# Performance work log

Hardware: AMD Instinct MI355X
Metric: run time of the kernel (lower is better)

## Reference

```python
import math
import jax
import jax.numpy as jnp
from jax import lax

D_MODEL = 1024
BATCH = 16
SEQ = 4096
DEPTH = 1
DEC_BATCH = 16
DEC_SEQ = 2048

N_META = 16
D_FF = 2816
EPS = 1e-6
H_A = 8
DH_A = 64
DV_A = 2 * DH_A
Q_BLOCK = 128
N_BUCKETS = 32
MAX_DISTANCE = 128
H_R = 16
N_R = 64
C_R = H_R * N_R
R_W = 64
R_A = 64
R_G = 128
LNX_EPS = 64e-5
ATT_QK = H_A * 2 * DH_A
ATT_V = H_A * DV_A
ATT_COLS = 2 * ATT_QK + ATT_V
RW_SIZES = (C_R, C_R, C_R, R_W, R_W, R_A, R_A, R_G)
RW_COLS = sum(RW_SIZES)
GATE_COLS = 2 * D_MODEL
N_IN = ATT_COLS + RW_COLS + GATE_COLS


def _split(x, sizes):
    cuts, acc = [], 0
    for s in sizes[:-1]:
        acc += s
        cuts.append(acc)
    return jnp.split(x, cuts, axis=-1)


def _rmsnorm(x, g):
    xf = x.astype(jnp.float32)
    y = xf * lax.rsqrt(jnp.mean(xf * xf, axis=-1, keepdims=True) + EPS)
    return (y * g.astype(jnp.float32)).astype(x.dtype)


def _swiglu(x, w_gate, w_up, w_down):
    return (jax.nn.silu(x @ w_gate) * (x @ w_up)) @ w_down


def _rel_bucket(rel):
    nb = N_BUCKETS // 2
    max_exact = nb // 2
    n = jnp.abs(rel)
    nf = jnp.maximum(n, 1).astype(jnp.float32)
    large = max_exact + (jnp.log(nf / max_exact) / math.log(MAX_DISTANCE / max_exact) * (nb - max_exact)).astype(jnp.int32)
    large = jnp.minimum(large, nb - 1)
    return (rel > 0).astype(jnp.int32) * nb + jnp.where(n < max_exact, n, large)


def _diff_attention(q, k, v, lam, rel_bias):
    B, L = q.shape[0], q.shape[1]
    n_blk = -(-L // Q_BLOCK)
    Lp = n_blk * Q_BLOCK
    qb = jnp.pad(q, ((0, 0), (0, Lp - L), (0, 0), (0, 0), (0, 0)))
    qb = jnp.moveaxis(qb.reshape(B, n_blk, Q_BLOCK, H_A, 2, DH_A), 1, 0)
    k1, k2 = k[..., 0, :], k[..., 1, :]
    k_pos = jnp.arange(L, dtype=jnp.int32)
    scale = DH_A ** -0.5
    table = rel_bias.astype(jnp.float32)

    def block(args):
        q_blk, start = args
        q_pos = start + jnp.arange(Q_BLOCK, dtype=jnp.int32)
        bias = jnp.transpose(table[_rel_bucket(k_pos[None, :] - q_pos[:, None])], (2, 0, 1))
        s1 = jnp.einsum('bqhd,bkhd->bhqk', q_blk[..., 0, :], k1) * scale + bias
        s2 = jnp.einsum('bqhd,bkhd->bhqk', q_blk[..., 1, :], k2) * scale + bias
        p = jax.nn.softmax(s1, axis=-1) - lam * jax.nn.softmax(s2, axis=-1)
        return jnp.einsum('bhqk,bkhd->bqhd', p, v)

    starts = jnp.arange(n_blk, dtype=jnp.int32) * Q_BLOCK
    out = lax.map(block, (qb, starts))
    return jnp.moveaxis(out, 0, 1).reshape(B, Lp, H_A, DV_A)[:, :L]


def _diff_attn_branch(p, l, P):
    B, L = p.shape[0], p.shape[1]
    q, k, v = _split(p.astype(jnp.float32), (ATT_QK, ATT_QK, ATT_V))
    q = q.reshape(B, L, H_A, 2, DH_A)
    k = k.reshape(B, L, H_A, 2, DH_A)
    v = v.reshape(B, L, H_A, DV_A)
    lam_init = 0.8 - 0.6 * math.exp(-0.3 * l)
    lam = (jnp.exp(jnp.sum(P['attn_lambda_q1'][l].astype(jnp.float32) * P['attn_lambda_k1'][l]))
           - jnp.exp(jnp.sum(P['attn_lambda_q2'][l].astype(jnp.float32) * P['attn_lambda_k2'][l])) + lam_init)
    o = _diff_attention(q, k, v, lam, P['rel_bias'])
    o = _rmsnorm(o, P['attn_subln'][l]) * (1.0 - lam_init)
    return o.reshape(B, L, ATT_V) @ P['w_attn_branch'][l]


def _centred_shift_mix(p, mu_prev, mu_next):
    prev = jnp.pad(p, ((0, 0), (1, 0), (0, 0)))[:, :-1]
    nxt = jnp.pad(p, ((0, 0), (0, 1), (0, 0)))[:, 1:]
    return p + mu_prev * (prev - p) + mu_next * (nxt - p)


def _wkv7_scan(r, w, k, v, a, b, reverse):
    def step(S, inp):
        r_t, w_t, k_t, v_t, a_t, b_t = inp
        sa = jnp.einsum('bhvk,bhk->bhv', S, a_t)
        S = S * w_t[:, :, None, :] + sa[..., None] * b_t[:, :, None, :] + v_t[..., None] * k_t[:, :, None, :]
        return S, jnp.einsum('bhvk,bhk->bhv', S, r_t)

    xs = tuple(jnp.moveaxis(t, 1, 0) for t in (r, w, k, v, a, b))
    S0 = jnp.zeros((r.shape[0], H_R, N_R, N_R), jnp.float32)
    _, ys = lax.scan(step, S0, xs, reverse=reverse)
    return jnp.moveaxis(ys, 0, 1)


def _rwkv7_direction(rh, vh, k, kk, wd, ad, w0, w2, a0, a2, k_a, r_k, reverse):
    B, L = k.shape[0], k.shape[1]
    logw = -jax.nn.softplus(-(w0 + jnp.tanh(wd) @ w2)) - 0.5
    decay = jnp.exp(-jnp.exp(logw)).reshape(B, L, H_R, N_R)
    a = jax.nn.sigmoid(a0 + ad @ a2)
    kd = (k * (1.0 + (a - 1.0) * k_a)).reshape(B, L, H_R, N_R)
    ah = a.reshape(B, L, H_R, N_R)
    y = _wkv7_scan(rh, decay, kd, vh, -kk, kk * ah, reverse)
    bonus = jnp.sum(rh * kd * r_k, axis=-1, keepdims=True) * vh
    return y, bonus


def _rwkv7_branch(p, l, P):
    B, L = p.shape[0], p.shape[1]
    p = _centred_shift_mix(p.astype(jnp.float32), P['rw_mu_prev'][l], P['rw_mu_next'][l])
    r, k, v, wd_f, wd_b, ad_f, ad_b, gd = _split(p, RW_SIZES)
    g = jax.nn.sigmoid(gd) @ P['rw_g2'][l]
    kk = (k * P['rw_k_k'][l]).reshape(B, L, H_R, N_R)
    kk = kk / jnp.maximum(jnp.sqrt(jnp.sum(kk * kk, axis=-1, keepdims=True)), 1e-12)
    rh = r.reshape(B, L, H_R, N_R)
    vh = v.reshape(B, L, H_R, N_R)
    y_f, bonus_f = _rwkv7_direction(rh, vh, k, kk, wd_f, ad_f, P['rw_w0'][l, 0], P['rw_w2'][l, 0],
                                    P['rw_a0'][l, 0], P['rw_a2'][l, 0], P['rw_k_a'][l], P['rw_r_k'][l], False)
    y_b, bonus_b = _rwkv7_direction(rh, vh, k, kk, wd_b, ad_b, P['rw_w0'][l, 1], P['rw_w2'][l, 1],
                                    P['rw_a0'][l, 1], P['rw_a2'][l, 1], P['rw_k_a'][l], P['rw_r_k'][l], True)
    y = y_f + y_b
    mu = jnp.mean(y, axis=-1, keepdims=True)
    var = jnp.mean(jnp.square(y - mu), axis=-1, keepdims=True)
    y = ((y - mu) * lax.rsqrt(var + LNX_EPS)).reshape(B, L, C_R) * P['rw_lnx_w'][l] + P['rw_lnx_b'][l]
    y = y + (bonus_f + bonus_b).reshape(B, L, C_R)
    return (y * g) @ P['w_rw_branch'][l]


def _layer(x, l, P):
    dt = x.dtype
    h = x + (0.5 * _swiglu(_rmsnorm(x, P['ffn1_norm'][l]), P['ffn1_w_gate'][l], P['ffn1_w_up'][l], P['ffn1_w_down'][l])).astype(dt)
    u = _rmsnorm(h, P['mix_norm'][l])
    p_att, p_rw, p_gate = _split(u @ P['w_in'][l], (ATT_COLS, RW_COLS, GATE_COLS))
    y_att = _diff_attn_branch(p_att, l, P)
    y_rw = _rwkv7_branch(p_rw, l, P)
    g_att, g_rw = jnp.split(jax.nn.sigmoid(p_gate.astype(jnp.float32)), 2, axis=-1)
    merged = g_att * y_att + g_rw * y_rw
    h = h + (merged @ P['w_out'][l]).astype(dt)
    h = h + (0.5 * _swiglu(_rmsnorm(h, P['ffn2_norm'][l]), P['ffn2_w_gate'][l], P['ffn2_w_up'][l], P['ffn2_w_down'][l])).astype(dt)
    return h


def _encode(x, P):
    B = x.shape[0]
    meta = jnp.broadcast_to(P['meta_tokens'].astype(x.dtype)[None], (B, N_META, D_MODEL))
    h = jnp.concatenate([meta, x], axis=1)
    for l in range(DEPTH):
        h = _layer(h, l, P)
    return _rmsnorm(h, P['final_norm'])[:, N_META:]


def setup_inputs(seed: int = 0) -> dict:
    key = jax.random.key(seed)
    ks = iter(jax.random.split(key, 48))
    f32 = jnp.float32

    def nrm(shape, scale):
        return jax.random.normal(next(ks), shape, f32) * scale

    def gain(shape):
        return 1.0 + nrm(shape, 0.02)

    def unif(shape, lo, hi):
        return jax.random.uniform(next(ks), shape, f32, lo, hi)

    return {
        'x_prompt': nrm((BATCH, SEQ, D_MODEL), 1.0),
        'x_sample': nrm((DEC_BATCH, DEC_SEQ, D_MODEL), 1.0),
        'meta_tokens': nrm((N_META, D_MODEL), 1.0),
        'rel_bias': nrm((N_BUCKETS, H_A), 0.5),
        'ffn1_norm': gain((DEPTH, D_MODEL)),
        'ffn1_w_gate': nrm((DEPTH, D_MODEL, D_FF), D_MODEL ** -0.5),
        'ffn1_w_up': nrm((DEPTH, D_MODEL, D_FF), D_MODEL ** -0.5),
        'ffn1_w_down': nrm((DEPTH, D_FF, D_MODEL), D_FF ** -0.5),
        'mix_norm': gain((DEPTH, D_MODEL)),
        'w_in': nrm((DEPTH, D_MODEL, N_IN), D_MODEL ** -0.5),
        'attn_lambda_q1': nrm((DEPTH, DH_A), 0.1),
        'attn_lambda_k1': nrm((DEPTH, DH_A), 0.1),
        'attn_lambda_q2': nrm((DEPTH, DH_A), 0.1),
        'attn_lambda_k2': nrm((DEPTH, DH_A), 0.1),
        'attn_subln': gain((DEPTH, DV_A)),
        'w_attn_branch': nrm((DEPTH, ATT_V, D_MODEL), ATT_V ** -0.5),
        'rw_mu_prev': unif((DEPTH, RW_COLS), 0.0, 0.5),
        'rw_mu_next': unif((DEPTH, RW_COLS), 0.0, 0.5),
        'rw_w0': unif((DEPTH, 2, C_R), -6.0, -1.0),
        'rw_w2': nrm((DEPTH, 2, R_W, C_R), 0.5 * R_W ** -0.5),
        'rw_a0': nrm((DEPTH, 2, C_R), 0.5),
        'rw_a2': nrm((DEPTH, 2, R_A, C_R), 0.5 * R_A ** -0.5),
        'rw_g2': nrm((DEPTH, R_G, C_R), R_G ** -0.5),
        'rw_k_k': 0.85 + nrm((DEPTH, C_R), 0.02),
        'rw_k_a': gain((DEPTH, C_R)),
        'rw_r_k': nrm((DEPTH, H_R, N_R), 0.1),
        'rw_lnx_w': gain((DEPTH, C_R)),
        'rw_lnx_b': nrm((DEPTH, C_R), 0.02),
        'w_rw_branch': nrm((DEPTH, C_R, D_MODEL), C_R ** -0.5),
# ... rest of the reference not shown
```

## Files before the change

### kernel.hip

```cpp
#include <hip/hip_runtime.h>
#include <hip/hip_cooperative_groups.h>
#include <stdint.h>
#include <string.h>
#include <stdio.h>
namespace cg = cooperative_groups;

typedef unsigned short u16;
typedef short bf16x8 __attribute__((ext_vector_type(8)));
typedef float f32x16 __attribute__((ext_vector_type(16)));
typedef float f32x4 __attribute__((ext_vector_type(4)));
typedef float f32x2 __attribute__((ext_vector_type(2)));
typedef unsigned u32x4 __attribute__((ext_vector_type(4)));
typedef unsigned u32x2 __attribute__((ext_vector_type(2)));
typedef __bf16 bf16x2_t __attribute__((ext_vector_type(2)));
typedef _Float16 f16x2_t __attribute__((ext_vector_type(2)));

#define NIN 8576
#define FFD 2816
#define EPSN 1e-6f
#define LOG2E 1.4426950408889634f
#define NGROUPS 6
#define PH_PER_G 13
#define NMETA_PH 4
#define NPHASES (1 + NMETA_PH + NGROUPS * PH_PER_G)
// ... 231 lines not shown
__device__ __forceinline__ void glds16(const void* gsrc, unsigned lds_dst) {
  unsigned keep;
  asm volatile("s_mov_b32 %0, m0\n\ts_mov_b32 m0, %2\n\ts_nop 0\n\tglobal_load_lds_dwordx4 %1, off\n\ts_mov_b32 m0, %0" : "=&s"(keep) : "v"(gsrc), "s"(lds_dst) : "memory");
}
struct GemmCtx {
  const u16* ap[2];
  const u16* wp[2];
  int wro[2], wsw[2], aro[2], asw[2];
  unsigned lds0;
  int tid, h;
};
__device__ __forceinline__ void g_init(GemmCtx& c, char* lds) {
  const int tid = ltid(), lane = tid & 63, wave = tid >> 6;
  const int wn = wave & 1, wt = wave >> 1, l32 = lane & 31;
  c.tid = tid; c.h = lane >> 5;
#pragma unroll
  for (int b = 0; b < 2; ++b) {
    const int wr = wn * 64 + b * 32 + l32, ar = wt * 64 + b * 32 + l32;
    c.wro[b] = wr * 64; c.wsw[b] = (wr >> 2) & 3;
    c.aro[b] = 8192 + ar * 64; c.asw[b] = (ar >> 2) & 3;
  }
  c.lds0 = __builtin_amdgcn_readfirstlane((unsigned)(uintptr_t)(LAS char*)lds + wave * 1024);
}
__device__ __forceinline__ void g_tile(GemmCtx& c, const u16* __restrict__ A, int lda, int M, int m0, const u16* __restrict__ W, int ldw, int n0) {
#pragma unroll
  for (int i = 0; i < 2; ++i) {
    const int q = c.tid + 256 * i, row = q >> 2, ch = (q & 3) ^ ((row >> 2) & 3);
    int ar = m0 + row; ar = ar < M ? ar : M - 1;
    c.ap[i] = A + (size_t)ar * lda + ch * 8;
    c.wp[i] = W + (size_t)(n0 + row) * ldw + ch * 8;
  }
}
__device__ __forceinline__ void g_stage(const GemmCtx& c, int kt) {
  const unsigned sb = c.lds0 + (kt & 3) * 16384;
#pragma unroll
  for (int i = 0; i < 2; ++i) {
    glds16(c.wp[i] + kt * 32, sb + i * 4096);
    glds16(c.ap[i] + kt * 32, sb + 8192 + i * 4096);
  }
}
__device__ __forceinline__ void g_prologue(const GemmCtx& c, int nk) {
#pragma unroll
  for (int s = 0; s < 3; ++s)
    if (s < nk) g_stage(c, s);
}
struct Frags { bf16x8 w[2][2], a[2][2]; };
__device__ __forceinline__ void g_read(Frags& f, const GemmCtx& c, int kt, const char* lds) {
  const char* st = lds + (kt & 3) * 16384;
#pragma unroll
  for (int ks = 0; ks < 2; ++ks)
#pragma unroll
    for (int b = 0; b < 2; ++b) {
      f.w[ks][b] = *(const bf16x8*)(st + c.wro[b] + (((ks * 2 + c.h) ^ c.wsw[b]) << 4));
      f.a[ks][b] = *(const bf16x8*)(st + c.aro[b] + (((ks * 2 + c.h) ^ c.asw[b]) << 4));
    }
}
__device__ __forceinline__ void g_mma(f32x16 (&acc)[2][2], const Frags& f) {
#pragma unroll
  for (int ks = 0; ks < 2; ++ks)
#pragma unroll
    for (int nb = 0; nb < 2; ++nb)
#pragma unroll
      for (int tb = 0; tb < 2; ++tb)
        acc[nb][tb] = __builtin_amdgcn_mfma_f32_32x32x16_bf16(f.w[ks][nb], f.a[ks][tb], acc[nb][tb], 0, 0, 0);
}
__device__ __forceinline__ void g_wait(int ks_needed, int issued_hi, bool drain_all) {
  const int allowed = issued_hi - ks_needed;
  if (drain_all || allowed <= 0) asm volatile("s_waitcnt vmcnt(0) lgkmcnt(0)" ::: "memory");
  else if (allowed == 1) asm volatile("s_waitcnt vmcnt(4) lgkmcnt(0)" ::: "memory");
  else asm volatile("s_waitcnt vmcnt(8) lgkmcnt(0)" ::: "memory");
  __builtin_amdgcn_s_barrier();
}
__device__ __forceinline__ void g_main(f32x16 (&acc)[2][2], const GemmCtx& c, int nk, char* lds) {
  Frags f0, f1;
  g_wait(0, nk - 1 < 2 ? nk - 1 : 2, true);
  if (3 < nk) g_stage(c, 3);
  g_read(f0, c, 0, lds);
  for (int kt = 0; kt < nk; kt += 2) {
    {
      const int hi = (kt + 3 < nk - 1) ? kt + 3 : nk - 1;
      g_wait(kt + 1, hi, false);
      if (kt + 4 < nk) g_stage(c, kt + 4);
      g_read(f1, c, kt + 1, lds);
      g_mma(acc, f0);
    }
    if (kt + 2 < nk) {
      const int hi = (kt + 4 < nk - 1) ? kt + 4 : nk - 1;
      g_wait(kt + 2, hi, false);
      if (kt + 5 < nk) g_stage(c, kt + 5);
      g_read(f0, c, kt + 2, lds);
    }
    g_mma(acc, f1);
  }
}
__device__ __forceinline__ void gemm_kloop(f32x16 (&acc)[2][2], const u16* __restrict__ A, int lda, int M, int m0,
                                           const u16* __restrict__ W, int ldw, int n0, int K, char* lds) {
  GemmCtx c;
  g_init(c, lds);
  g_tile(c, A, lda, M, m0, W, ldw, n0);
  asm volatile("s_waitcnt vmcnt(0)" ::: "memory");
  __builtin_amdgcn_s_barrier();
  g_prologue(c, K >> 5);
  g_main(acc, c, K >> 5, lds);
}

__device__ __forceinline__ void zero_acc(f32x16 (&acc)[2][2]) {
#pragma unroll
  for (int a = 0; a < 2; ++a)
#pragma unroll
    for (int b = 0; b < 2; ++b)
#pragma unroll
      for (int r = 0; r < 16; ++r) acc[a][b][r] = 0.f;
}

template <class F>
__device__ __forceinline__ void gemm_phase(const u16* A, int lda, int M, const u16* W, int K, int N, char* lds, int* ctr, F&& epi) {
  const int nN = N >> 7, nM = (M + 127) >> 7, nt = nN * nM, nk = K >> 5;
  const int xcd = (int)xb_xcc_id() & 7;
  const int tq = nt >> 3, trm = nt & 7;
  const int tstart = xcd < trm ? xcd * (tq + 1) : trm * (tq + 1) + (xcd - trm) * tq;
  const int tcnt = tq + (xcd < trm ? 1 : 0);
  auto decode = [&](int off, int& tm, int& tn) {
    const int id = tstart + off, nig = 8 * nN, grp = id / nig, fm = grp * 8;
    const int gsz = (nM - fm) < 8 ? (nM - fm) : 8, idl = id - grp * nig;
    tm = fm + idl % gsz; tn = idl / gsz;
  };
  GemmCtx c;
  g_init(c, lds);
  const int wave = c.tid >> 6;
  volatile int* bw = (volatile int*)(lds + 65536);
  int* myctr = ctr + xcd;
  int par = 0;
  if (c.tid == 0) bw[2] = atomicAdd(myctr, 1);
  asm volatile("s_waitcnt vmcnt(0) lgkmcnt(0)" ::: "memory");
  __builtin_amdgcn_s_barrier();
  int off = bw[2];
  int tm = 0, tn = 0;
  if (off < tcnt) { decode(off, tm, tn); g_tile(c, A, lda, M, tm * 128, W, K, tn * 128); g_prologue(c, nk); }
  while (off < tcnt) {
    f32x16 acc[2][2];
    zero_acc(acc);
    g_main(acc, c, nk, lds);
    const int ctm = tm, ctn = tn;
    par ^= 1;
    if (c.tid == 0) bw[2 + par] = atomicAdd(myctr, 1);
    asm volatile("s_waitcnt lgkmcnt(0)" ::: "memory");
    __builtin_amdgcn_s_barrier();
    off = bw[2 + par];
    if (off < tcnt) { decode(off, tm, tn); g_tile(c, A, lda, M, tm * 128, W, K, tn * 128); g_prologue(c, nk); }
    epi(acc, ctn * 128 + (wave & 1) * 64, ctm * 128 + (wave >> 1) * 64);
  }
}

__device__ __forceinline__ void epi_swiglu(const f32x16 (&acc)[2][2], int nbase, int tbase, int M, const float* ss, u16* ACT) {
  const int lane = ltid() & 63, l32 = lane & 31, h = lane >> 5;
  const int cb = (nbase >> 6) * 32;
#pragma unroll
  for (int tb = 0; tb < 2; ++tb) {
    const int tok = tbase + tb * 32 + l32;
    if (tok < M) {
      const float rs = rsqrtf(ss[tok] * (1.f / 1024.f) + EPSN);
      u16* dst = ACT + (size_t)tok * FFD + cb + 4 * h;
#pragma unroll
      for (int i = 0; i < 4; ++i) {
        float o[4];
#pragma unroll
        for (int j = 0; j < 4; ++j) {
          const float g = acc[0][tb][4 * i + j] * rs, u = acc[1][tb][4 * i + j] * rs;
          o[j] = g * sigm(g) * u;
        }
        *(u32x2*)(dst + 8 * i) = (u32x2){pk_bf16(o[0], o[1]), pk_bf16(o[2], o[3])};
      }
    }
  }
}

template <int MODE>
__device__ __forceinline__ void epi_resid(const f32x16 (&acc)[2][2], int nbase, int tbase, CP& p, const Grp& G) {
  const int lane = ltid() & 63, l32 = lane & 31, h = lane >> 5;
  const float scale = MODE == 1 ? 1.f : 0.5f;
  float* ssout = MODE == 0 ? p.ss1 : (MODE == 1 ? p.ss2 : p.ss3);
#pragma unroll
  for (int tb = 0; tb < 2; ++tb) {
    const int tok = tbase + tb * 32 + l32;
    const bool valid = tok < G.Mx;
    float sq = 0.f;
    if (valid) {
      float* hp = p.H + (size_t)tok * 1024;
      u16* hb = p.HB + (size_t)tok * 1024;
      const float* rp = G.x + (size_t)tok * 1024;
#pragma unroll
      for (int nb = 0; nb < 2; ++nb)
#pragma unroll
        for (int i = 0; i < 4; ++i) {
          const int n = nbase + nb * 32 + 8 * i + 4 * h;
          f32x4 r;
          if (MODE == 0) r = *(const f32x4*)(rp + n);
          else { const u32x2 rb = *(const u32x2*)(hb + n); r = (f32x4){bf_lo(rb.x), bf_hi(rb.x), bf_lo(rb.y), bf_hi(rb.y)}; }
          f32x4 v;
          v.x = r.x + scale * acc[nb][tb][4 * i + 0];
          v.y = r.y + scale * acc[nb][tb][4 * i + 1];
          v.z = r.z + scale * acc[nb][tb][4 * i + 2];
          v.w = r.w + scale * acc[nb][tb][4 * i + 3];
          sq += v.x * v.x + v.y * v.y + v.z * v.z + v.w * v.w;
          if (MODE == 2) *(f32x4*)(hp + n) = v;
          else *(u32x2*)(hb + n) = (u32x2){pk_bf16(v.x, v.y), pk_bf16(v.z, v.w)};
        }
    }
    sq += __shfl_xor(sq, 32);
    if (valid && h == 0) atomicAdd(ssout + tok, sq);
  }
}

__device__ void phase_mix(CP& p, const Grp& G) {
  const int total = G.M * 432;
  for (int idx = blockIdx.x * 256 + ltid(); idx < total; idx += gridDim.x * 256) {
    const int row = idx / 432, ch = idx - row * 432;
    int s, t;
    if (row < G.Mx) { s = row >> G.lgS; t = 16 + (row & (G.S - 1)); } else { s = (row - G.Mx) >> 4; t = (row - G.Mx) & 15; }
    const int col = ch * 8;
    const u16* pc = p.P + (size_t)row * NIN + 3072 + col;
    const u32x4 c = *(const u32x4*)pc;
    u32x4 pv = {0, 0, 0, 0}, nx = {0, 0, 0, 0};
    if (t > 0) pv = *(const u32x4*)(p.P + (size_t)rowof(G, s, t - 1) * NIN + 3072 + col);
    if (t < G.L - 1) nx = *(const u32x4*)(p.P + (size_t)rowof(G, s, t + 1) * NIN + 3072 + col);
    const f32x4 mp0 = *(const f32x4*)(p.mu_prev + col), mp1 = *(const f32x4*)(p.mu_prev + col + 4);
    const f32x4 mn0 = *(const f32x4*)(p.mu_next + col), mn1 = *(const f32x4*)(p.mu_next + col + 4);
    float o[8];
#pragma unroll
    for (int e = 0; e < 4; ++e) {
      const float c0 = bf_lo(c[e]), c1 = bf_hi(c[e]);
      const float mpa = e < 2 ? mp0[2 * e] : mp1[2 * e - 4], mpb = e < 2 ? mp0[2 * e + 1] : mp1[2 * e - 3];
      const float mna = e < 2 ? mn0[2 * e] : mn1[2 * e - 4], mnb = e < 2 ? mn0[2 * e + 1] : mn1[2 * e - 3];
      o[2 * e] = c0 + mpa * (bf_lo(pv[e]) - c0) + mna * (bf_lo(nx[e]) - c0);
      o[2 * e + 1] = c1 + mpb * (bf_hi(pv[e]) - c1) + mnb * (bf_hi(nx[e]) - c1);
    }
    if (col < 3072) {
      const int sec = col >> 10, ci = col & 1023, head = ci >> 6, c0 = ci & 63;
      const size_t ro = ((size_t)row * 16 + head) * 192 + sec * 64 + c0;
      const u32x4 pk = (u32x4){pk_f16(o[0], o[1]), pk_f16(o[2], o[3]), pk_f16(o[4], o[5]), pk_f16(o[6], o[7])};
      *(u32x4*)(p.RKV + ro) = pk;
      if (sec == 1) { *(u32x4*)(p.DIR0 + ro) = pk; *(u32x4*)(p.DIR1 + ro) = pk; }
    } else {
      const int fc = col - 3072;
      if (fc < 128) {
#pragma unroll
        for (int e = 0; e < 8; ++e) o[e] = 1.f - 2.f / (1.f + __expf(2.f * o[e]));
      } else if (fc >= 256) {
#pragma unroll
        for (int e = 0; e < 8; ++e) o[e] = sigm(o[e]);
      }
      *(u32x4*)(p.F + (size_t)row * 384 + fc) = (u32x4){pk_bf16(o[0], o[1]), pk_bf16(o[2], o[3]), pk_bf16(o[4], o[5]), pk_bf16(o[6], o[7])};
    }
  }
}

__device__ __forceinline__ void epi_decay(const f32x16 (&acc)[2][2], int nbase, int tbase, int M, const float* w0, u16* DIR) {
  const int lane = ltid() & 63, l32 = lane & 31, h = lane >> 5;
  const int head = nbase >> 6;
#pragma unroll
  for (int tb = 0; tb < 2; ++tb) {
    const int tok = tbase + tb * 32 + l32;
    if (tok < M) {
      u16* dst = DIR + ((size_t)tok * 16 + head) * 192;
#pragma unroll
      for (int nb = 0; nb < 2; ++nb)
#pragma unroll
        for (int i = 0; i < 4; ++i) {
          const int c = nb * 32 + 8 * i + 4 * h;
          const f32x4 w = *(const f32x4*)(w0 + nbase + c);
          float o[4];
#pragma unroll
          for (int j = 0; j < 4; ++j) o[j] = 0.6065306597126334f * sigm(w[j] + acc[nb][tb][4 * i + j]);
          *(u32x2*)(dst + c) = (u32x2){pk_f16(o[0], o[1]), pk_f16(o[2], o[3])};
        }
    }
  }
}

__device__ __forceinline__ void epi_adir(const f32x16 (&acc)[2][2], int nbase, int tbase, int M, CP& p, int dir) {
  const int lane = ltid() & 63, l32 = lane & 31, h = lane >> 5;
  const int head = nbase >> 6;
  u16* DIR = dir ? p.DIR1 : p.DIR0;
  const float* a0 = p.rw_a0 + dir * 1024;
#pragma unroll
  for (int tb = 0; tb < 2; ++tb) {
    const int tok = tbase + tb * 32 + l32;
    const bool valid = tok < M;
    const int tk = valid ? tok : M - 1;
    const size_t rec = ((size_t)tk * 16 + head) * 192;
    float nsq = 0.f;
#pragma unroll
    for (int nb = 0; nb < 2; ++nb)
#pragma unroll
      for (int i = 0; i < 4; ++i) {
        const int c = nb * 32 + 8 * i + 4 * h;
        const u32x2 kr = *(const u32x2*)(DIR + rec + 64 + c);
        const f32x4 kkw = *(const f32x4*)(p.k_k + nbase + c);
        const float q0 = h_lo(kr.x) * kkw[0], q1 = h_hi(kr.x) * kkw[1], q2 = h_lo(kr.y) * kkw[2], q3 = h_hi(kr.y) * kkw[3];
        nsq += q0 * q0 + q1 * q1 + q2 * q2 + q3 * q3;
      }
    nsq += __shfl_xor(nsq, 32);
    const float inv = 1.f / fmaxf(sqrtf(nsq), 1e-12f);
    if (valid) {
#pragma unroll
      for (int nb = 0; nb < 2; ++nb)
// ... 263 lines not shown
        for (int e = 0; e < 4; ++e) w[e] = pk_bf16(sacc[8 * s2 + 2 * e], sacc[8 * s2 + 2 * e + 1]);
        pf[s2] = __builtin_bit_cast(bf16x8, w);
      }
      __builtin_amdgcn_sched_barrier(0);
#pragma unroll
      for (int s2 = 0; s2 < 2; ++s2)
#pragma unroll
        for (int mb = 0; mb < 4; ++mb)
          O[mb] = __builtin_amdgcn_mfma_f32_32x32x16_bf16(vf[mb][s2], pf[s2], O[mb], 0, 0, 0);
    }
    const float lt = lrun + __shfl_xor(lrun, 32);
    if (br == 0) {
      const float i1 = 1.f / lt;
#pragma unroll
      for (int mb = 0; mb < 4; ++mb)
#pragma unroll
        for (int i = 0; i < 4; ++i)
          if (q < L) *(u32x2*)(odst + mb * 32 + 8 * i + 4 * h) = (u32x2){pk_bf16(O[mb][4 * i] * i1, O[mb][4 * i + 1] * i1), pk_bf16(O[mb][4 * i + 2] * i1, O[mb][4 * i + 3] * i1)};
    } else {
      const float i2 = lam / lt;
      float ssq = 0.f;
#pragma unroll
      for (int mb = 0; mb < 4; ++mb)
#pragma unroll
        for (int i = 0; i < 4; ++i) {
          u32x2 w = {0, 0};
          if (q < L) w = *(const u32x2*)(odst + mb * 32 + 8 * i + 4 * h);
          const float o0 = bf_lo(w.x) - O[mb][4 * i] * i2, o1v = bf_hi(w.x) - O[mb][4 * i + 1] * i2, o2 = bf_lo(w.y) - O[mb][4 * i + 2] * i2, o3 = bf_hi(w.y) - O[mb][4 * i + 3] * i2;
          O[mb][4 * i] = o0; O[mb][4 * i + 1] = o1v; O[mb][4 * i + 2] = o2; O[mb][4 * i + 3] = o3;
          ssq += o0 * o0 + o1v * o1v + o2 * o2 + o3 * o3;
        }
      ssq += __shfl_xor(ssq, 32);
      const float rn = rsqrtf(ssq * (1.f / 128.f) + EPSN) * 0.8f;
      if (q < L) {
#pragma unroll
        for (int mb = 0; mb < 4; ++mb)
#pragma unroll
          for (int i = 0; i < 4; ++i) {
            const int dv = mb * 32 + 8 * i + 4 * h;
            const f32x4 g = *(const f32x4*)(p.subln + dv);
            *(u32x2*)(odst + dv) = (u32x2){pk_bf16(O[mb][4 * i] * rn * g.x, O[mb][4 * i + 1] * rn * g.y),
                                           pk_bf16(O[mb][4 * i + 2] * rn * g.z, O[mb][4 * i + 3] * rn * g.w)};
          }
      }
    }
  }
}

__device__ void phase_mixer(CP& p, const Grp& G, int g, char* lds) {
  if (G.nseq == 4) { for (int t = blockIdx.x; t < 256; t += gridDim.x) scan_task<8>(p, G, t, lds); }
  else { for (int t = blockIdx.x; t < 256; t += gridDim.x) scan_task<4>(p, G, t, lds); }
  const int nqb = G.S >> 7;
  const int natt = G.nseq * 8 * nqb;
  const float lam = p.lam[0];
  int* shw = (int*)(lds + 65536 - 16);
  while (true) {
    __syncthreads();
    if (ltid() == 0) *shw = atomicAdd(p.cnt + g, 1);
    __syncthreads();
    const int t = *shw;
    if (t >= natt) break;
    const int qb = t % nqb, r = t / nqb, hd = r & 7, s = r >> 3;
    attn_tile(p, G, s, hd, qb, lds, lam);
  }
}

__device__ void phase_post(CP& p, const Grp& G) {
  const int lane = ltid() & 63;
  const int nw = gridDim.x * 4;
  const int c0 = lane * 16, head = lane >> 2, hc = (lane & 3) * 16;
  for (int row = blockIdx.x * 4 + (ltid() >> 6); row < G.Mx; row += nw) {
    float y[16];
    {
      const u32x4 a0 = *(const u32x4*)(p.Y0 + (size_t)row * 1024 + c0), a1 = *(const u32x4*)(p.Y0 + (size_t)row * 1024 + c0 + 8);
      const u32x4 b0 = *(const u32x4*)(p.Y1 + (size_t)row * 1024 + c0), b1 = *(const u32x4*)(p.Y1 + (size_t)row * 1024 + c0 + 8);
#pragma unroll
      for (int e = 0; e < 4; ++e) {
        y[2 * e] = bf_lo(a0[e]) + bf_lo(b0[e]); y[2 * e + 1] = bf_hi(a0[e]) + bf_hi(b0[e]);
        y[8 + 2 * e] = bf_lo(a1[e]) + bf_lo(b1[e]); y[8 + 2 * e + 1] = bf_hi(a1[e]) + bf_hi(b1[e]);
      }
    }
    float s1 = 0.f;
#pragma unroll
    for (int e = 0; e < 16; ++e) s1 += y[e];
    s1 = reduce4(s1);
    const float mu = s1 * (1.f / 64.f);
    float s2 = 0.f;
#pragma unroll
    for (int e = 0; e < 16; ++e) { const float d = y[e] - mu; s2 += d * d; }
    s2 = reduce4(s2);
    const float rstd = rsqrtf(s2 * (1.f / 64.f) + 64e-5f);
    const size_t rec = ((size_t)row * 16 + head) * 192 + hc;
    float rr[16], vv[16], kd[16];
    {
      const u32x4 r0 = *(const u32x4*)(p.RKV + rec), r1 = *(const u32x4*)(p.RKV + rec + 8);
      const u32x4 v0 = *(const u32x4*)(p.RKV + rec + 128), v1 = *(const u32x4*)(p.RKV + rec + 136);
      const u32x4 f0 = *(const u32x4*)(p.DIR0 + rec + 64), f1 = *(const u32x4*)(p.DIR0 + rec + 72);
      const u32x4 g0 = *(const u32x4*)(p.DIR1 + rec + 64), g1 = *(const u32x4*)(p.DIR1 + rec + 72);
#pragma unroll
      for (int e = 0; e < 4; ++e) {
        rr[2 * e] = h_lo(r0[e]); rr[2 * e + 1] = h_hi(r0[e]); rr[8 + 2 * e] = h_lo(r1[e]); rr[8 + 2 * e + 1] = h_hi(r1[e]);
        vv[2 * e] = h_lo(v0[e]); vv[2 * e + 1] = h_hi(v0[e]); vv[8 + 2 * e] = h_lo(v1[e]); vv[8 + 2 * e + 1] = h_hi(v1[e]);
        kd[2 * e] = h_lo(f0[e]) + h_lo(g0[e]); kd[2 * e + 1] = h_hi(f0[e]) + h_hi(g0[e]);
        kd[8 + 2 * e] = h_lo(f1[e]) + h_lo(g1[e]); kd[8 + 2 * e + 1] = h_hi(f1[e]) + h_hi(g1[e]);
      }
    }
    float bs = 0.f;
#pragma unroll
    for (int e = 0; e < 16; ++e) bs += rr[e] * kd[e] * p.r_k[c0 + e];
    bs = reduce4(bs);
    const u32x4 g0 = *(const u32x4*)(p.G + (size_t)row * 1024 + c0), g1 = *(const u32x4*)(p.G + (size_t)row * 1024 + c0 + 8);
    float o[16];
#pragma unroll
    for (int e = 0; e < 16; ++e) {
      const unsigned gw = e < 8 ? g0[e >> 1] : g1[(e - 8) >> 1];
      const float gg = (e & 1) ? bf_hi(gw) : bf_lo(gw);
      o[e] = ((y[e] - mu) * rstd * p.lnx_w[c0 + e] + p.lnx_b[c0 + e] + bs * vv[e]) * gg;
    }
    u16* dst = (u16*)p.H + (size_t)row * 1024 + c0;
    *(u32x4*)dst = (u32x4){pk_bf16(o[0], o[1]), pk_bf16(o[2], o[3]), pk_bf16(o[4], o[5]), pk_bf16(o[6], o[7])};
    *(u32x4*)(dst + 8) = (u32x4){pk_bf16(o[8], o[9]), pk_bf16(o[10], o[11]), pk_bf16(o[12], o[13]), pk_bf16(o[14], o[15])};
  }
}

__device__ void phase_final(CP& p, const Grp& G) {
  const int lane = ltid() & 63;
  const int nw = gridDim.x * 4;
  for (int row = blockIdx.x * 4 + (ltid() >> 6); row < G.Mx; row += nw) {
    const float rs = rsqrtf(p.ss3[row] * (1.f / 1024.f) + EPSN);
    const float* hp = p.H + (size_t)row * 1024;
    float* op = G.out + (size_t)row * 1024;
#pragma unroll
    for (int i = 0; i < 4; ++i) {
      const f32x4 v = *(const f32x4*)(hp + i * 256 + lane * 4);
      const f32x4 g = *(const f32x4*)(p.final_norm + i * 256 + lane * 4);
      *(f32x4*)(op + i * 256 + lane * 4) = (f32x4){v.x * rs * g.x, v.y * rs * g.y, v.z * rs * g.z, v.w * rs * g.w};
    }
  }
}

__device__ void run_phase(CP& p, int ph, char* lds) {
  int* gctr = p.cnt + 64 + ph * 64;
  if (ph == 0) { phase_prep(p, lds); return; }
  int g, k;
  if (ph <= NMETA_PH) { g = -1; k = ph - 1; }
  else { g = (ph - 1 - NMETA_PH) / PH_PER_G; k = (ph - 1 - NMETA_PH) - g * PH_PER_G; }
  const Grp G = get_grp(p, g);
  const int Mall = G.M;
  const int M = G.Mx;
  u16* Pout = G.meta ? p.PM : p.P;
  switch (k) {
    case 0: phase_rows(p, G); break;
    case 1:
      gemm_phase(p.HB, 1024, M, p.W1A, 1024, 2 * FFD, lds, gctr, [&](const f32x16 (&acc)[2][2], int nb, int tb) { epi_swiglu(acc, nb, tb, M, p.ss0, p.ACT); });
      break;
    case 2:
      gemm_phase(p.ACT, FFD, M, p.WD1, FFD, 1024, lds, gctr, [&](const f32x16 (&acc)[2][2], int nb, int tb) { epi_resid<0>(acc, nb, tb, p, G); });
      break;
    case 3:
      gemm_phase(p.HB, 1024, M, p.WIN, 1024, NIN, lds, gctr, [&](const f32x16 (&acc)[2][2], int nbase, int tbase) {
        const int lane = ltid() & 63, l32 = lane & 31, h = lane >> 5;
#pragma unroll
        for (int tb = 0; tb < 2; ++tb) {
          const int tok = tbase + tb * 32 + l32;
          if (tok < M) {
            const float rs = rsqrtf(p.ss1[tok] * (1.f / 1024.f) + EPSN);
            if (!G.meta && nbase >= 2048 && nbase < 3072) {
              const int s = tok >> G.lgS, t = 16 + (tok & (G.S - 1));
              const int Lp = (G.L + 31) & ~31;
              const int pos = (t & ~12) | ((t & 4) << 1) | ((t & 8) >> 1);
              u16* vt = p.VT + ((size_t)(s * 1024 + (nbase - 2048)) * Lp) + pos;
#pragma unroll
              for (int nb = 0; nb < 2; ++nb)
#pragma unroll
                for (int r = 0; r < 16; ++r) {
                  const int dvl = nb * 32 + 8 * (r >> 2) + 4 * h + (r & 3);
                  vt[(size_t)dvl * Lp] = bf16_1(acc[nb][tb][r] * rs);
                }
            } else {
              u16* dst = Pout + (size_t)tok * NIN + nbase + 4 * h;
#pragma unroll
              for (int nb = 0; nb < 2; ++nb)
#pragma unroll
                for (int i = 0; i < 4; ++i)
                  *(u32x2*)(dst + nb * 32 + 8 * i) = (u32x2){pk_bf16(acc[nb][tb][4 * i] * rs, acc[nb][tb][4 * i + 1] * rs),
                                                             pk_bf16(acc[nb][tb][4 * i + 2] * rs, acc[nb][tb][4 * i + 3] * rs)};
            }
          }
        }
      });
      break;
    case 4: phase_mix(p, G); break;
    case 5:
      gemm_phase(p.F, 384, Mall, p.W2F, 64, 1024, lds, gctr, [&](const f32x16 (&acc)[2][2], int nb, int tb) { epi_decay(acc, nb, tb, Mall, p.rw_w0, p.DIR0); });
      gemm_phase(p.F + 64, 384, Mall, p.W2B, 64, 1024, lds, gctr + 8, [&](const f32x16 (&acc)[2][2], int nb, int tb) { epi_decay(acc, nb, tb, Mall, p.rw_w0 + 1024, p.DIR1); });
      gemm_phase(p.F + 128, 384, Mall, p.A2F, 64, 1024, lds, gctr + 16, [&](const f32x16 (&acc)[2][2], int nb, int tb) { epi_adir(acc, nb, tb, Mall, p, 0); });
      gemm_phase(p.F + 192, 384, Mall, p.A2B, 64, 1024, lds, gctr + 24, [&](const f32x16 (&acc)[2][2], int nb, int tb) { epi_adir(acc, nb, tb, Mall, p, 1); });
      gemm_phase(p.F + 256, 384, Mall, p.G2T, 128, 1024, lds, gctr + 32, [&](const f32x16 (&acc)[2][2], int nbase, int tbase) {
        const int lane = ltid() & 63, l32 = lane & 31, h = lane >> 5;
#pragma unroll
        for (int tb = 0; tb < 2; ++tb) {
          const int tok = tbase + tb * 32 + l32;
          if (tok < Mall) {
            u16* dst = p.G + (size_t)tok * 1024 + nbase + 4 * h;
#pragma unroll
            for (int nb = 0; nb < 2; ++nb)
#pragma unroll
              for (int i = 0; i < 4; ++i)
                *(u32x2*)(dst + nb * 32 + 8 * i) = (u32x2){pk_bf16(acc[nb][tb][4 * i], acc[nb][tb][4 * i + 1]), pk_bf16(acc[nb][tb][4 * i + 2], acc[nb][tb][4 * i + 3])};
          }
        }
      });
      break;
    case 6: phase_mixer(p, G, g, lds); break;
    case 7: phase_post(p, G); break;
    case 8: {
      const int nN = 8, nM = (M + 127) >> 7, nt = nN * nM;
      const int wave = ltid() >> 6;
      const int lane = ltid() & 63, l32 = lane & 31, h = lane >> 5;
      const int xcd = blockIdx.x & 7, g8 = gridDim.x >> 3;
      const int tq = nt >> 3, trm = nt & 7;
      const int tstart = xcd < trm ? xcd * (tq + 1) : trm * (tq + 1) + (xcd - trm) * tq;
      const int tcnt = tq + (xcd < trm ? 1 : 0);
      for (int off = blockIdx.x >> 3; off < tcnt; off += g8) {
        const int id = tstart + off, nig = 8 * nN, grp = id / nig, fm = grp * 8;
        const int gsz = (nM - fm) < 8 ? (nM - fm) : 8, idl = id - grp * nig;
        const int tm = fm + idl % gsz, tn = idl / gsz;
        const int nbase = tn * 128 + (wave & 1) * 64, tbase = tm * 128 + (wave >> 1) * 64;
#pragma unroll 1
        for (int pass = 0; pass < 2; ++pass) {
          f32x16 acc[2][2];
          zero_acc(acc);
          gemm_kloop(acc, pass ? (const u16*)p.H : p.O, 1024, M, tm * 128, pass ? p.WRW : p.WATT, 1024, tn * 128, 1024, lds);
#pragma unroll
          for (int tb = 0; tb < 2; ++tb) {
            const int tok = tbase + tb * 32 + l32;
            if (tok < M) {
              const u16* gp = p.P + (size_t)tok * NIN + 6528 + pass * 1024 + nbase + 4 * h;
              u16* dst = p.MERGED + (size_t)tok * 1024 + nbase + 4 * h;
#pragma unroll
              for (int nb = 0; nb < 2; ++nb)
#pragma unroll
                for (int i = 0; i < 4; ++i) {
                  const u32x2 ga = *(const u32x2*)(gp + nb * 32 + 8 * i);
                  float o0 = sigm(bf_lo(ga.x)) * acc[nb][tb][4 * i];
                  float o1 = sigm(bf_hi(ga.x)) * acc[nb][tb][4 * i + 1];
                  float o2 = sigm(bf_lo(ga.y)) * acc[nb][tb][4 * i + 2];
                  float o3 = sigm(bf_hi(ga.y)) * acc[nb][tb][4 * i + 3];
                  if (pass) {
                    const u32x2 pv = *(const u32x2*)(dst + nb * 32 + 8 * i);
                    o0 += bf_lo(pv.x); o1 += bf_hi(pv.x); o2 += bf_lo(pv.y); o3 += bf_hi(pv.y);
                  }
                  *(u32x2*)(dst + nb * 32 + 8 * i) = (u32x2){pk_bf16(o0, o1), pk_bf16(o2, o3)};
                }
            }
          }
        }
      }
    } break;
    case 9:
      gemm_phase(p.MERGED, 1024, M, p.WOUT, 1024, 1024, lds, gctr, [&](const f32x16 (&acc)[2][2], int nb, int tb) { epi_resid<1>(acc, nb, tb, p, G); });
      break;
    case 10:
      gemm_phase(p.HB, 1024, M, p.W2A, 1024, 2 * FFD, lds, gctr, [&](const f32x16 (&acc)[2][2], int nb, int tb) { epi_swiglu(acc, nb, tb, M, p.ss2, p.ACT); });
      break;
    case 11:
      gemm_phase(p.ACT, FFD, M, p.WD2, FFD, 1024, lds, gctr, [&](const f32x16 (&acc)[2][2], int nb, int tb) { epi_resid<2>(acc, nb, tb, p, G); });
      break;
    case 12: phase_final(p, G); break;
  }
}

__global__ void __launch_bounds__(256, 2) mega(Params p, int ph_lo, int ph_hi, int coop) {
  __shared__ __attribute__((aligned(16))) char lds[65536 + 16];
  uint4& xb_words = *(uint4*)(lds + 65536);
  CP* pp = (CP*)__builtin_amdgcn_kernarg_segment_ptr();
  asm volatile("" : "+s"(pp));
  if (threadIdx.x == 0) xb_words = make_uint4(0u, 0u, 0u, 0u);
  __syncthreads();
  const XcdBarrier xb = xcd_barrier_post(pp->bar, (volatile LAS unsigned*)&xb_words);
  for (int ph = ph_lo; ph < ph_hi; ++ph) {
    run_phase(*pp, ph, lds);
    if (coop && ph + 1 < ph_hi) {
      if (ph == 0) cg::this_grid().sync();
      else xcd_barrier(xb);
    }
  }
}

extern "C" void kernel_launch(void* const* d_in, const int* in_sizes, int n_in, void* d_out, int out_size, void* d_ws,
                              size_t ws_size, hipStream_t stream) {
  Params p;
  memset(&p, 0, sizeof(p));
  const float** f = (const float**)&p;
  for (int i = 0; i < 35; ++i) f[i] = (const float*)d_in[i];
  p.out = (float*)d_out;
  char* w = (char*)d_ws;
  size_t off = 0;
  auto alloc = [&](size_t bytes) { char* r = w + off; off += (bytes + 255) & ~(size_t)255; return r; };
  p.W1A = (u16*)alloc((size_t)2 * FFD * 1024 * 2);
  p.WD1 = (u16*)alloc((size_t)1024 * FFD * 2);
  p.WIN = (u16*)alloc((size_t)NIN * 1024 * 2);
  p.WATT = (u16*)alloc((size_t)1024 * 1024 * 2);
  p.WRW = (u16*)alloc((size_t)1024 * 1024 * 2);
  p.WOUT = (u16*)alloc((size_t)1024 * 1024 * 2);
  p.W2A = (u16*)alloc((size_t)2 * FFD * 1024 * 2);
  p.WD2 = (u16*)alloc((size_t)1024 * FFD * 2);
  p.W2F = (u16*)alloc((size_t)1024 * 64 * 2);
  p.W2B = (u16*)alloc((size_t)1024 * 64 * 2);
  p.A2F = (u16*)alloc((size_t)1024 * 64 * 2);
  p.A2B = (u16*)alloc((size_t)1024 * 64 * 2);
  p.G2T = (u16*)alloc((size_t)1024 * 128 * 2);
  p.lut = (float*)alloc(8 * 512 * 4);
  p.cnt = (int*)alloc((64 + NPHASES * 64) * 4);
  p.lam = (float*)alloc(256);
  p.bar = (unsigned*)alloc(XCD_BAR_WORDS * 4);
  const size_t R = MAXROWS;
  p.H = (float*)alloc(R * 1024 * 4);
  p.HB = (u16*)alloc(R * 1024 * 2);
  p.ACT = (u16*)alloc(R * FFD * 2);
  p.Y0 = p.ACT;
  p.Y1 = p.ACT + R * 1024;
  p.F = p.ACT + R * 2048;
  p.P = (u16*)alloc(R * NIN * 2);
  p.RKV = (u16*)alloc(R * 16 * 192 * 2);
  p.DIR0 = (u16*)alloc(R * 16 * 192 * 2);
  p.DIR1 = (u16*)alloc(R * 16 * 192 * 2);
  p.G = (u16*)alloc(R * 1024 * 2);
  p.O = (u16*)alloc(R * 1024 * 2);
  p.MERGED = (u16*)alloc(R * 1024 * 2);
  p.VT = (u16*)alloc((size_t)8 * 8 * 128 * 2080 * 2);
  p.PM = (u16*)alloc((size_t)16 * NIN * 2);
  p.ss0 = (float*)alloc(R * 4);
  p.ss1 = (float*)alloc(R * 4);
  p.ss2 = (float*)alloc(R * 4);
  p.ss3 = (float*)alloc(R * 4);
  if (off > ws_size) { fprintf(stderr, "workspace too small: need %zu have %zu\n", off, ws_size); return; }
  static int grid_blocks = 0;
  if (!grid_blocks) {
    int dev = 0, cus = 0, per_cu = 0;
    hipGetDevice(&dev);
    hipDeviceGetAttribute(&cus, hipDeviceAttributeMultiprocessorCount, dev);
    hipOccupancyMaxActiveBlocksPerMultiprocessor(&per_cu, mega, 256, 0);
    per_cu = 2;
    grid_blocks = cus * per_cu;
  }
  hipMemsetAsync(p.bar, 0, XCD_BAR_WORDS * 4, stream);
  hipMemsetAsync(p.cnt, 0, (64 + NPHASES * 64) * 4, stream);
  int ph_lo = 0, ph_hi = NPHASES, coop = 1;
  void* args[] = {&p, &ph_lo, &ph_hi, &coop};
  hipError_t e = hipLaunchCooperativeKernel((void*)mega, dim3(grid_blocks), dim3(256), args, 0, stream);
  if (e != hipSuccess) fprintf(stderr, "cooperative launch failed: %s (grid %d)\n", hipGetErrorString(e), grid_blocks);
}
```

Before: 18.71 ms.

## Use 256x128 GEMM tiles with double accumulators for all projection phases

New measurement: 17.74 ms. 5.1% less time.

```diff
diff --git a/kernel.hip b/kernel.hip
--- a/kernel.hip
+++ b/kernel.hip
@@ -407,6 +407,117 @@
   }
 }
 
+struct WideCtx {
+  const u16* ap[4];
+  const u16* wp[2];
+  int wro[2], wsw[2], aro[2][2], asw[2][2];
+  unsigned lds0;
+  int tid, h;
+};
+__device__ __forceinline__ void h_init(WideCtx& c, char* lds) {
+  const int tid = ltid(), lane = tid & 63, wave = tid >> 6;
+  const int wn = wave & 1, wt = wave >> 1, l32 = lane & 31;
+  c.tid = tid; c.h = lane >> 5;
+#pragma unroll
+  for (int b = 0; b < 2; ++b) {
+    const int wr = wn * 64 + b * 32 + l32;
+    c.wro[b] = wr * 64; c.wsw[b] = (wr >> 2) & 3;
+#pragma unroll
+    for (int j = 0; j < 2; ++j) {
+      const int ar = j * 128 + wt * 64 + b * 32 + l32;
+      c.aro[j][b] = 8192 + ar * 64; c.asw[j][b] = (ar >> 2) & 3;
+    }
+  }
+  c.lds0 = __builtin_amdgcn_readfirstlane((unsigned)(uintptr_t)(LAS char*)lds + wave * 1024);
+}
+__device__ __forceinline__ void h_tile(WideCtx& c, const u16* __restrict__ A, int lda, int M, int m0, const u16* __restrict__ W, int ldw, int n0) {
+#pragma unroll
+  for (int i = 0; i < 2; ++i) {
+    const int q = c.tid + 256 * i, row = q >> 2, ch = (q & 3) ^ ((row >> 2) & 3);
+    c.wp[i] = W + (size_t)(n0 + row) * ldw + ch * 8;
+  }
+#pragma unroll
+  for (int i = 0; i < 4; ++i) {
+    const int q = c.tid + 256 * i, row = q >> 2, ch = (q & 3) ^ ((row >> 2) & 3);
+    int ar = m0 + row; ar = ar < M ? ar : M - 1;
+    c.ap[i] = A + (size_t)ar * lda + ch * 8;
+  }
+}
+__device__ __forceinline__ void h_stage(const WideCtx& c, int kt) {
+  const unsigned sb = c.lds0 + (kt & 1) * 24576;
+#pragma unroll
+  for (int i = 0; i < 2; ++i) glds16(c.wp[i] + kt * 32, sb + i * 4096);
+#pragma unroll
+  for (int i = 0; i < 4; ++i) glds16(c.ap[i] + kt * 32, sb + 8192 + i * 4096);
+}
+__device__ __forceinline__ void h_main(f32x16 (&acc0)[2][2], f32x16 (&acc1)[2][2], const WideCtx& c, int nk, char* lds) {
+  const int h = c.h;
+  for (int kt = 0; kt < nk; ++kt) {
+    asm volatile("s_waitcnt vmcnt(0)" ::: "memory");
+    __builtin_amdgcn_s_barrier();
+    if (kt + 1 < nk) h_stage(c, kt + 1);
+    const char* st = lds + (kt & 1) * 24576;
+#pragma unroll
+    for (int ks = 0; ks < 2; ++ks) {
+      bf16x8 wf[2], a0[2], a1[2];
+#pragma unroll
+      for (int b = 0; b < 2; ++b) {
+        wf[b] = *(const bf16x8*)(st + c.wro[b] + (((ks * 2 + h) ^ c.wsw[b]) << 4));
+        a0[b] = *(const bf16x8*)(st + c.aro[0][b] + (((ks * 2 + h) ^ c.asw[0][b]) << 4));
+        a1[b] = *(const bf16x8*)(st + c.aro[1][b] + (((ks * 2 + h) ^ c.asw[1][b]) << 4));
+      }
+#pragma unroll
+      for (int nb = 0; nb < 2; ++nb)
+#pragma unroll
+        for (int tb = 0; tb < 2; ++tb) {
+          acc0[nb][tb] = __builtin_amdgcn_mfma_f32_32x32x16_bf16(wf[nb], a0[tb], acc0[nb][tb], 0, 0, 0);
+          acc1[nb][tb] = __builtin_amdgcn_mfma_f32_32x32x16_bf16(wf[nb], a1[tb], acc1[nb][tb], 0, 0, 0);
+        }
+    }
+  }
+}
+template <class F>
+__device__ __forceinline__ void gemm_phase_w(const u16* A, int lda, int M, const u16* W, int K, int N, char* lds, int* ctr, F&& epi) {
+  const int nN = N >> 7, nM = (M + 255) >> 8, nt = nN * nM, nk = K >> 5;
+  const int xcd = (int)xb_xcc_id() & 7;
+  const int tq = nt >> 3, trm = nt & 7;
+  const int tstart = xcd < trm ? xcd * (tq + 1) : trm * (tq + 1) + (xcd - trm) * tq;
+  const int tcnt = tq + (xcd < trm ? 1 : 0);
+  auto decode = [&](int off, int& tm, int& tn) {
+    const int id = tstart + off, nig = 4 * nN, grp = id / nig, fm = grp * 4;
+    const int gsz = (nM - fm) < 4 ? (nM - fm) : 4, idl = id - grp * nig;
+    tm = fm + idl % gsz; tn = idl / gsz;
+  };
+  WideCtx c;
+  h_init(c, lds);
+  const int wave = c.tid >> 6;
+  volatile int* bw = (volatile int*)(lds + 65536);
+  int* myctr = ctr + xcd;
+  int par = 0;
+  if (c.tid == 0) bw[2] = atomicAdd(myctr, 1);
+  asm volatile("s_waitcnt vmcnt(0) lgkmcnt(0)" ::: "memory");
+  __builtin_amdgcn_s_barrier();
+  int off = bw[2];
+  int tm = 0, tn = 0;
+  if (off < tcnt) { decode(off, tm, tn); h_tile(c, A, lda, M, tm * 256, W, K, tn * 128); h_stage(c, 0); }
+  while (off < tcnt) {
+    f32x16 acc0[2][2], acc1[2][2];
+    zero_acc(acc0);
+    zero_acc(acc1);
+    h_main(acc0, acc1, c, nk, lds);
+    const int ctm = tm, ctn = tn;
+    par ^= 1;
+    if (c.tid == 0) bw[2 + par] = atomicAdd(myctr, 1);
+    asm volatile("s_waitcnt lgkmcnt(0)" ::: "memory");
+    __builtin_amdgcn_s_barrier();
+    off = bw[2 + par];
+    if (off < tcnt) { decode(off, tm, tn); h_tile(c, A, lda, M, tm * 256, W, K, tn * 128); h_stage(c, 0); }
+    epi(acc0, ctn * 128 + (wave & 1) * 64, ctm * 256 + (wave >> 1) * 64);
+    epi(acc1, ctn * 128 + (wave & 1) * 64, ctm * 256 + 128 + (wave >> 1) * 64);
+  }
+}
+
+
 __device__ __forceinline__ void epi_swiglu(const f32x16 (&acc)[2][2], int nbase, int tbase, int M, const float* ss, u16* ACT) {
   const int lane = ltid() & 63, l32 = lane & 31, h = lane >> 5;
   const int cb = (nbase >> 6) * 32;
@@ -976,13 +1087,13 @@
   switch (k) {
     case 0: phase_rows(p, G); break;
     case 1:
-      gemm_phase(p.HB, 1024, M, p.W1A, 1024, 2 * FFD, lds, gctr, [&](const f32x16 (&acc)[2][2], int nb, int tb) { epi_swiglu(acc, nb, tb, M, p.ss0, p.ACT); });
+      gemm_phase_w(p.HB, 1024, M, p.W1A, 1024, 2 * FFD, lds, gctr, [&](const f32x16 (&acc)[2][2], int nb, int tb) { epi_swiglu(acc, nb, tb, M, p.ss0, p.ACT); });
       break;
     case 2:
-      gemm_phase(p.ACT, FFD, M, p.WD1, FFD, 1024, lds, gctr, [&](const f32x16 (&acc)[2][2], int nb, int tb) { epi_resid<0>(acc, nb, tb, p, G); });
+      gemm_phase_w(p.ACT, FFD, M, p.WD1, FFD, 1024, lds, gctr, [&](const f32x16 (&acc)[2][2], int nb, int tb) { epi_resid<0>(acc, nb, tb, p, G); });
       break;
     case 3:
-      gemm_phase(p.HB, 1024, M, p.WIN, 1024, NIN, lds, gctr, [&](const f32x16 (&acc)[2][2], int nbase, int tbase) {
+      gemm_phase_w(p.HB, 1024, M, p.WIN, 1024, NIN, lds, gctr, [&](const f32x16 (&acc)[2][2], int nbase, int tbase) {
         const int lane = ltid() & 63, l32 = lane & 31, h = lane >> 5;
 #pragma unroll
         for (int tb = 0; tb < 2; ++tb) {
@@ -1083,13 +1194,13 @@
       }
     } break;
     case 9:
-      gemm_phase(p.MERGED, 1024, M, p.WOUT, 1024, 1024, lds, gctr, [&](const f32x16 (&acc)[2][2], int nb, int tb) { epi_resid<1>(acc, nb, tb, p, G); });
+      gemm_phase_w(p.MERGED, 1024, M, p.WOUT, 1024, 1024, lds, gctr, [&](const f32x16 (&acc)[2][2], int nb, int tb) { epi_resid<1>(acc, nb, tb, p, G); });
       break;
     case 10:
-      gemm_phase(p.HB, 1024, M, p.W2A, 1024, 2 * FFD, lds, gctr, [&](const f32x16 (&acc)[2][2], int nb, int tb) { epi_swiglu(acc, nb, tb, M, p.ss2, p.ACT); });
+      gemm_phase_w(p.HB, 1024, M, p.W2A, 1024, 2 * FFD, lds, gctr, [&](const f32x16 (&acc)[2][2], int nb, int tb) { epi_swiglu(acc, nb, tb, M, p.ss2, p.ACT); });
       break;
     case 11:
-      gemm_phase(p.ACT, FFD, M, p.WD2, FFD, 1024, lds, gctr, [&](const f32x16 (&acc)[2][2], int nb, int tb) { epi_resid<2>(acc, nb, tb, p, G); });
+      gemm_phase_w(p.ACT, FFD, M, p.WD2, FFD, 1024, lds, gctr, [&](const f32x16 (&acc)[2][2], int nb, int tb) { epi_resid<2>(acc, nb, tb, p, G); });
       break;
     case 12: phase_final(p, G); break;
   }
```
